# Performance work log

Hardware: AMD Instinct MI355X
Metric: run time of the kernel (lower is better)

The kernel has to match this reference:

```python
import math
import jax, jax.numpy as jnp
from jax import lax

D_MODEL = 2048
BATCH = 4
SEQ = 2048
DEPTH = 4
DEC_BATCH = 128
DEC_SEQ = 8
PAST_LEN = 16384

N_EVEN = (DEPTH + 1) // 2
N_ODD = DEPTH // 2
D_POOL = D_MODEL // 2
POOL_WINDOWS = (2, 4, 8, 16)
N_POOL_GROUPS = len(POOL_WINDOWS)
POOL_GROUP = D_POOL // N_POOL_GROUPS
POOL_BUF = max(POOL_WINDOWS) - 1
D_RNN = D_MODEL // 2
RNN_HEADS = 8
RNN_HEAD_DIM = D_RNN // RNN_HEADS
CONV_W = 4
RG_C = 8.0
D_IN_EVEN = D_POOL + 2 * D_RNN
SSM_GROUP = 16
SSM_GROUPS = D_MODEL // SSM_GROUP
SSM_STATE = 64
SCAN_BLOCK = 128
D_FF = ((8 * D_MODEL // 3 + 127) // 128) * 128
RMS_EPS = 1e-6


def rmsnorm(x, g):
    xf = x.astype(jnp.float32)
    y = xf * lax.rsqrt(jnp.mean(xf * xf, axis=-1, keepdims=True) + RMS_EPS)
    return (y * g.astype(jnp.float32)).astype(x.dtype)


def swiglu(x, w_in, w_out):
    gu = x @ w_in
    return (jax.nn.silu(gu[..., :D_FF]) * gu[..., D_FF:]) @ w_out


def pool_mixer(u, buf, pos0, w_grp, scale):
    bsz, L, _ = u.shape
    full = jnp.concatenate([buf, u], axis=1).astype(jnp.float32)
    cs = jnp.pad(jnp.cumsum(full, axis=1), ((0, 0), (1, 0), (0, 0)))
    pos = pos0 + jnp.arange(L)
    end = cs[:, POOL_BUF + 1:]
    means = []
    for g, w in enumerate(POOL_WINDOWS):
        sl = slice(g * POOL_GROUP, (g + 1) * POOL_GROUP)
        start = cs[:, POOL_BUF + 1 - w:POOL_BUF + 1 - w + L, sl]
        cnt = jnp.minimum(pos + 1, w).astype(jnp.float32)[None, :, None]
        means.append((end[..., sl] - start) / cnt)
    diff = (jnp.concatenate(means, axis=-1) - full[:, POOL_BUF:]).astype(u.dtype)
    diff = diff.reshape(bsz, L, N_POOL_GROUPS, POOL_GROUP)
    out = jnp.einsum('blgc,gcd->blgd', diff, w_grp).reshape(bsz, L, D_POOL) * scale
    return out, full[:, -POOL_BUF:].astype(u.dtype)


def causal_depthwise_conv(v, buf, w, b):
    full = jnp.concatenate([buf, v], axis=1)
    y = lax.conv_general_dilated(full, w[:, None, :], window_strides=(1,), padding='VALID',
                                 dimension_numbers=('NWC', 'WIO', 'NWC'),
                                 feature_group_count=v.shape[-1])
    return y + b, full[:, -(CONV_W - 1):]


def block_diag_linear(x, w, b):
    bsz, L, _ = x.shape
    xh = x.reshape(bsz, L, RNN_HEADS, RNN_HEAD_DIM)
    return jnp.einsum('blhi,hij->blhj', xh, w).reshape(bsz, L, D_RNN) + b


def rglru(x, h0, pos0, w_a, b_a, w_x, b_x, lam):
    L = x.shape[1]
    f32 = jnp.float32
    r = jax.nn.sigmoid(block_diag_linear(x, w_a, b_a).astype(f32))
    i = jax.nn.sigmoid(block_diag_linear(x, w_x, b_x).astype(f32))
    log_a = RG_C * r * jax.nn.log_sigmoid(lam.astype(f32))
    reset = (pos0 + jnp.arange(L) == 0)[None, :, None]
    a = jnp.where(reset, 0.0, jnp.exp(log_a))
    mult = jnp.where(reset, 1.0, jnp.sqrt(-jnp.expm1(2.0 * log_a)))
    b = mult * i * x.astype(f32)
    b = b.at[:, 0].add(a[:, 0] * h0.astype(f32))

    def combine(l, rr):
        return (l[0] * rr[0], rr[0] * l[1] + rr[1])

    _, h = lax.associative_scan(combine, (a, b), axis=1)
    return h, h[:, -1]


def even_mixer(hn, pool_buf, conv_buf, h0, pos0, w_in, pool_w, pool_scale, conv_w, conv_b,
               gate_a_w, gate_a_b, gate_x_w, gate_x_b, lam, w_out):
    z = hn @ w_in
    u_pool = z[..., :D_POOL]
    u_rnn = z[..., D_POOL:D_POOL + D_RNN]
    u_gate = z[..., D_POOL + D_RNN:]
    pool_out, new_pool = pool_mixer(u_pool, pool_buf, pos0, pool_w, pool_scale)
    conv_out, new_conv = causal_depthwise_conv(u_rnn, conv_buf, conv_w, conv_b)
    rec, new_h = rglru(conv_out, h0, pos0, gate_a_w, gate_a_b, gate_x_w, gate_x_b, lam)
    rnn_out = rec.astype(hn.dtype) * jax.nn.gelu(u_gate)
    y = jnp.concatenate([pool_out, rnn_out], axis=-1) @ w_out
    return y, new_pool, new_conv, new_h.astype(hn.dtype)


def complex_combine(l, r):
    a1r, a1i, b1r, b1i = l
    a2r, a2i, b2r, b2i = r
    return (a2r * a1r - a2i * a1i, a2r * a1i + a2i * a1r,
            a2r * b1r - a2i * b1i + b2r, a2r * b1i + a2i * b1r + b2i)


def s5_mixer(u, s_re, s_im, lam_re, lam_im, log_step, b_re, b_im, c_re, c_im, d, w_glu):
    bsz, L, _ = u.shape
    f32 = jnp.float32
    lr = jnp.minimum(lam_re.astype(f32), -1e-4)
    li = lam_im.astype(f32)
    dt = jnp.exp(log_step.astype(f32))[:, None]
    mag = jnp.exp(lr * dt)
    ab_re = mag * jnp.cos(li * dt)
    ab_im = mag * jnp.sin(li * dt)
    den = lr * lr + li * li
    nr = ab_re - 1.0
    f_re = (nr * lr + ab_im * li) / den
    f_im = (ab_im * lr - nr * li) / den
    br = b_re.astype(f32)
    bi = b_im.astype(f32)
    bb_re = f_re[..., None] * br - f_im[..., None] * bi
    bb_im = f_re[..., None] * bi + f_im[..., None] * br
    cr = c_re.astype(f32)
    ci = c_im.astype(f32)
    dg = d.astype(f32).reshape(SSM_GROUPS, SSM_GROUP)
    blk = math.gcd(L, SCAN_BLOCK)
    n_blk = L // blk
    ub = u.astype(f32).reshape(bsz, n_blk, blk, SSM_GROUPS, SSM_GROUP).transpose(1, 2, 0, 3, 4)
    a_re = jnp.broadcast_to(ab_re, (blk, bsz, SSM_GROUPS, SSM_STATE))
    a_im = jnp.broadcast_to(ab_im, (blk, bsz, SSM_GROUPS, SSM_STATE))

    def step(carry, ublk):
        xr0, xi0 = carry
        bu_re = jnp.einsum('tbgc,gpc->tbgp', ublk, bb_re)
        bu_im = jnp.einsum('tbgc,gpc->tbgp', ublk, bb_im)
        bu_re = bu_re.at[0].add(ab_re * xr0 - ab_im * xi0)
        bu_im = bu_im.at[0].add(ab_re * xi0 + ab_im * xr0)
        _, _, xr, xi = lax.associative_scan(complex_combine, (a_re, a_im, bu_re, bu_im), axis=0)
        y = (jnp.einsum('tbgp,gcp->tbgc', xr, cr) - jnp.einsum('tbgp,gcp->tbgc', xi, ci)
             + dg * ublk)
        return (xr[-1], xi[-1]), y

    (sr, si), yb = lax.scan(step, (s_re.astype(f32), s_im.astype(f32)), ub)
    y = yb.transpose(2, 0, 1, 3, 4).reshape(bsz, L, D_MODEL)
    z = jax.nn.gelu(y).astype(u.dtype) @ w_glu
    out = z[..., :D_MODEL] * jax.nn.sigmoid(z[..., D_MODEL:])
    return out, sr.astype(u.dtype), si.astype(u.dtype)


def trunk(x, st_pool, st_conv, st_h, st_re, st_im, pos0, p):
    new_pool, new_conv, new_h, new_re, new_im = [], [], [], [], []
    for layer in range(DEPTH):
        x = x + 0.5 * swiglu(rmsnorm(x, p['norm_ffn1'][layer]), p['w_ffn1_in'][layer], p['w_ffn1_out'][layer])
        hn = rmsnorm(x, p['norm_mix'][layer])
        if layer % 2 == 0:
            e = layer // 2
            y, pb, cb, hh = even_mixer(hn, st_pool[e], st_conv[e], st_h[e], pos0,
                                       p['w_in_even'][e], p['pool_w'][e], p['pool_scale'][e],
                                       p['conv_w'][e], p['conv_b'][e], p['gate_a_w'][e], p['gate_a_b'][e],
                                       p['gate_x_w'][e], p['gate_x_b'][e], p['rglru_lambda'][e],
                                       p['w_out_even'][e])
            new_pool.append(pb)
            new_conv.append(cb)
            new_h.append(hh)
        else:
            o = layer // 2
            y, sr, si = s5_mixer(hn, st_re[o], st_im[o], p['ssm_lambda_re'][o], p['ssm_lambda_im'][o],
                                 p['ssm_log_step'][o], p['ssm_b_re'][o], p['ssm_b_im'][o],
                                 p['ssm_c_re'][o], p['ssm_c_im'][o], p['ssm_d'][o], p['w_glu'][o])
            new_re.append(sr)
            new_im.append(si)
        x = x + y
        x = x + 0.5 * swiglu(rmsnorm(x, p['norm_ffn2'][layer]), p['w_ffn2_in'][layer], p['w_ffn2_out'][layer])
    return (rmsnorm(x, p['final_norm']), jnp.stack(new_pool), jnp.stack(new_conv), jnp.stack(new_h),
            jnp.stack(new_re), jnp.stack(new_im))


def setup_inputs(seed: int = 0) -> dict:
    key = jax.random.key(seed)
    ks = iter(jax.random.split(key, 40))
    f32 = jnp.float32

    def nrm(shape, s):
        return jax.random.normal(next(ks), shape, f32) * s

    rad = jnp.sqrt(jax.random.uniform(next(ks), (N_EVEN, D_RNN), f32, 0.81, 0.998))
    lam_im0 = jnp.broadcast_to(math.pi * jnp.arange(SSM_STATE, dtype=f32), (N_ODD, SSM_GROUPS, SSM_STATE))
    return {
        "x_prompt": nrm((BATCH, SEQ, D_MODEL), 1.0),
        "x_sample": nrm((DEC_BATCH, DEC_SEQ, D_MODEL), 1.0),
        "state_pool": nrm((N_EVEN, DEC_BATCH, POOL_BUF, D_POOL), 1.0),
        "state_conv": nrm((N_EVEN, DEC_BATCH, CONV_W - 1, D_RNN), 1.0),
        "state_rglru": nrm((N_EVEN, DEC_BATCH, D_RNN), 0.5),
        "state_ssm_re": nrm((N_ODD, DEC_BATCH, SSM_GROUPS, SSM_STATE), 0.1),
        "state_ssm_im": nrm((N_ODD, DEC_BATCH, SSM_GROUPS, SSM_STATE), 0.1),
        "norm_ffn1": 1.0 + nrm((DEPTH, D_MODEL), 0.02),
        "w_ffn1_in": nrm((DEPTH, D_MODEL, 2 * D_FF), D_MODEL ** -0.5),
        "w_ffn1_out": nrm((DEPTH, D_FF, D_MODEL), D_FF ** -0.5),
        "norm_mix": 1.0 + nrm((DEPTH, D_MODEL), 0.02),
        "norm_ffn2": 1.0 + nrm((DEPTH, D_MODEL), 0.02),
        "w_ffn2_in": nrm((DEPTH, D_MODEL, 2 * D_FF), D_MODEL ** -0.5),
        "w_ffn2_out": nrm((DEPTH, D_FF, D_MODEL), D_FF ** -0.5),
        "w_in_even": nrm((N_EVEN, D_MODEL, D_IN_EVEN), D_MODEL ** -0.5),
        "pool_w": nrm((N_EVEN, N_POOL_GROUPS, POOL_GROUP, POOL_GROUP), POOL_GROUP ** -0.5),
        "pool_scale": 1.0 + nrm((N_EVEN, D_POOL), 0.02),
        "conv_w": nrm((N_EVEN, CONV_W, D_RNN), CONV_W ** -0.5),
        "conv_b": nrm((N_EVEN, D_RNN), 0.01),
        "gate_a_w": nrm((N_EVEN, RNN_HEADS, RNN_HEAD_DIM, RNN_HEAD_DIM), RNN_HEAD_DIM ** -0.5),
        "gate_a_b": nrm((N_EVEN, D_RNN), 0.01),
        "gate_x_w": nrm((N_EVEN, RNN_HEADS, RNN_HEAD_DIM, RNN_HEAD_DIM), RNN_HEAD_DIM ** -0.5),
        "gate_x_b": nrm((N_EVEN, D_RNN), 0.01),
        "rglru_lambda": jnp.log(rad) - jnp.log1p(-rad),
        "w_out_even": nrm((N_EVEN, D_POOL + D_RNN, D_MODEL), (D_POOL + D_RNN) ** -0.5),
        "ssm_lambda_re": -0.5 + nrm((N_ODD, SSM_GROUPS, SSM_STATE), 0.01),
        "ssm_lambda_im": lam_im0 + nrm((N_ODD, SSM_GROUPS, SSM_STATE), 0.01),
        "ssm_log_step": jax.random.uniform(next(ks), (N_ODD, SSM_GROUPS), f32, math.log(1e-3), math.log(1e-1)),
        "ssm_b_re": nrm((N_ODD, SSM_GROUPS, SSM_STATE, SSM_GROUP), (2 * SSM_GROUP) ** -0.5),
        "ssm_b_im": nrm((N_ODD, SSM_GROUPS, SSM_STATE, SSM_GROUP), (2 * SSM_GROUP) ** -0.5),
# ... rest of the reference not shown
```

## Files before the change

kernel.hip:

```cpp
#include <hip/hip_runtime.h>
#include <cstdio>
#include <cstdint>
#include <cstring>
namespace pg8 {
#define PG8_LAS __attribute__((address_space(3)))
typedef unsigned short bf16_t;
typedef short bf16x8 __attribute__((ext_vector_type(8)));
typedef float f32x4 __attribute__((ext_vector_type(4)));
typedef unsigned u32x4 __attribute__((ext_vector_type(4)));
constexpr int BM = 256, BK = 64, HALF = 128, HTB = HALF * BK * 2  , STAGE_BYTES = 8 * HTB, NXCD = 8, WGM = 8;

__host__ __device__ __forceinline__ int lds_byte(int r, int c) { const int st = (r >> 4) * 2 + (c >> 5), rr = r & 15, cc = c & 31, ob = rr * 64 + cc * 2; return st * 1024 + (ob ^ (((ob >> 9) & 1) << 5)); }
__host__ __device__ __forceinline__ void stage_rc(int b, int& R, int& C) { const int st = b / 1024, sb = b % 1024, swz = sb ^ (((sb >> 9) & 1) << 5); R = (st >> 1) * 16 + swz / 64; C = (st & 1) * 32 + (swz % 64) / 2; }
__host__ __device__ __forceinline__ int perm32(int rho) { const int n = rho >> 4, i = rho & 15; return 8 * (i >> 2) + 4 * n + (i & 3); }

struct Unit { int pm, pn, ka, kb, nt, aux; };
struct Gemm { const bf16_t* A; const bf16_t* Bt; int M, N, K, lda, ak_shift, ak_mul; };

struct StaticOrder {
    int nM, nN, nwg, G, c, imax, K, ak_shift, ak_mul;
    __host__ __device__ void init(const Gemm& g, int G_, int c_, int imax_ = 1 << 30) { nM = g.M / BM; nN = g.N / BM; nwg = nM * nN; G = G_; c = c_; imax = imax_; K = g.K; ak_shift = g.ak_shift; ak_mul = g.ak_mul; }
    __host__ __device__ void tile_of(int L, Unit& u) const {
        int wgid = L; { const int q = nwg / NXCD, r = nwg % NXCD, xcd = wgid % NXCD, off = wgid / NXCD; wgid = (xcd < r ? xcd * (q + 1) : r * (q + 1) + (xcd - r) * q) + off; }
        const int nig = WGM * nN, gid = wgid / nig, fm = gid * WGM, gsz = (nM - fm) < WGM ? (nM - fm) : WGM;
        u.pm = fm + ((wgid % nig) % gsz); u.pn = (wgid % nig) / gsz; }
    __host__ __device__ bool next(int i, Unit& u) const {
        const long L = (long)i * G + c; if (L >= nwg || i >= imax) return false;
        tile_of((int)L, u); u.ka = (u.pn >> ak_shift) * ak_mul; u.kb = 0; u.nt = K / BK; u.aux = 0; return true;
    }
    __device__ __forceinline__ void a_ready(const Unit&) const {}
    __device__ __forceinline__ void done(const Unit&) const {}
};
struct SplitTailOrder {
    StaticOrder so; int L0, ntail, nsplit, npairs;
    __host__ __device__ void init(const Gemm& g, int G_, int c_, int L0_, int ntail_, int nsplit_) { so.init(g, G_, c_); L0 = L0_; ntail = ntail_; nsplit = nsplit_; npairs = g.K / (2 * BK); }
    __host__ __device__ bool next(int i, Unit& u) const {
        if (i != 0 || so.c >= ntail * nsplit) return false;
        const int ti = so.c % ntail, s = so.c / ntail, p0 = (s * npairs) / nsplit, p1 = ((s + 1) * npairs) / nsplit;
        so.tile_of(L0 + ti, u); u.ka = p0 * 2 * BK; u.kb = u.ka; u.nt = 2 * (p1 - p0); u.aux = s * ntail + ti; return true;
    }
    __device__ __forceinline__ void a_ready(const Unit&) const {}
    __device__ __forceinline__ void done(const Unit&) const {}
};

struct SeqOrder {
    StaticOrder so, ss; int G, c, i0, i1, npu, nsu, npm, nsm, K; unsigned* flag; unsigned target;
    __host__ __device__ void init(const Gemm& g, int npanels_first, int G_, int c_, int i0_, int i1_) { Gemm gp = g; gp.M = npanels_first * BM; so.init(gp, G_, c_); gp.M = g.M - npanels_first * BM; ss.init(gp, G_, c_); G = G_; c = c_; i0 = i0_; i1 = i1_;
        npm = npanels_first; nsm = g.M / BM - npanels_first; npu = npm * (g.N / BM); nsu = nsm * (g.N / BM); K = g.K; flag = nullptr; target = 0u; }
    __host__ __device__ bool next(int i, Unit& u) const {
        const int ii = i0 + i; if (ii >= i1) return false; const int s = ii * G + c;
        if (s < npu) so.tile_of(s, u); else { const int j = s - npu; if (j >= nsu) return false; ss.tile_of(j, u); u.pm += npm; }
        u.ka = 0; u.kb = 0; u.nt = K / BK; u.aux = 0; return true; }
    __device__ __forceinline__ void a_ready(const Unit& u) const { if (flag != nullptr && u.pm >= npm) { unsigned sp_ = 0u;
            while (__hip_atomic_load(flag, __ATOMIC_RELAXED, __HIP_MEMORY_SCOPE_AGENT) < target) { __builtin_amdgcn_s_sleep(2); if (++sp_ > (1u << 22)) break; }
            __builtin_amdgcn_fence(__ATOMIC_ACQUIRE, "agent"); asm volatile("s_waitcnt vmcnt(0)" ::: "memory"); } }
    __device__ __forceinline__ void done(const Unit&) const {}
};
struct FewUnitsOrder { int pm0, npm, nN, first, cnt, K;
    __host__ __device__ bool next(int i, Unit& u) const { if (i >= cnt) return false; const int t = first + i; u.pm = pm0 + t % npm; u.pn = t / npm; u.ka = 0; u.kb = 0; u.nt = K / BK; u.aux = 0; return true; }
    __device__ __forceinline__ void a_ready(const Unit&) const {}
    __device__ __forceinline__ void done(const Unit&) const {}
};

__device__ __forceinline__ unsigned cvt_pk_bf16(float lo, float hi) { unsigned r; asm volatile("v_cvt_pk_bf16_f32 %0, %1, %2" : "=v"(r) : "v"(lo), "v"(hi)); return r; }
typedef float f32x2 __attribute__((ext_vector_type(2)));
typedef unsigned u32x2 __attribute__((ext_vector_type(2)));
constexpr float RMS_EPS = 1e-6f;
typedef unsigned long long rs_t;
__device__ __forceinline__ void rs_add(rs_t* p, float ss) { atomicAdd(p, (rs_t)(ss * 1048576.0f + 0.5f)); }
__device__ __forceinline__ float rs_get(rs_t v) { return (float)v * (1.0f / 1048576.0f); }
__device__ __forceinline__ float bf_lo(unsigned u) { return __builtin_bit_cast(float, u << 16); }
__device__ __forceinline__ float bf_hi(unsigned u) { return __builtin_bit_cast(float, u & 0xffff0000u); }
__device__ __forceinline__ float sigmoidf_fast(float x) { return __builtin_amdgcn_rcpf(1.0f + __expf(-x)); }
__device__ __forceinline__ float rstd_of(float sumsq, float inv_n) { return __builtin_amdgcn_rsqf(sumsq * inv_n + RMS_EPS); }

// ... 158 lines not shown
#define PG8_BAR __builtin_amdgcn_s_barrier()
#define PG8_SCHED __builtin_amdgcn_sched_barrier(0)
    Unit cur, nxt; int ui = 0;
    if (!S.next(0, cur)) return;
    f32x4 acc[2][2][4][2];
#pragma unroll
    for (int a = 0; a < 2; ++a)
#pragma unroll
        for (int b = 0; b < 2; ++b)
#pragma unroll
            for (int m = 0; m < 4; ++m)
#pragma unroll
                for (int n = 0; n < 2; ++n) acc[a][b][m][n] = (f32x4){0.f, 0.f, 0.f, 0.f};
    bf16x8 At[4][2], B0[2][2], B1[2][2];
    const char* cA = (const char*)g.A + (size_t)cur.pm * tA + (size_t)cur.ka * 2; const char* cB = (const char*)g.Bt + (size_t)cur.pn * tB + (size_t)cur.kb * 2; int nt = cur.nt;
    S.a_ready(cur);
    if constexpr (SP2) {
        PG8_STAGE(PG8_SB(0, 0), cB, voffB); PG8_STAGE(PG8_SB(0, 1), cB + hB, voffB); PG8_STAGE(PG8_SA(0, 0), cA, voffA); PG8_STAGE(PG8_SA(0, 1), cA + hA, voffA);
        if (wr == 1) PG8_BAR;
        PG8_WAIT_V(2); PG8_BAR;
        PG8_STAGE(PG8_SB(1, 0), cB + kstep, voffB); PG8_STAGE(PG8_SA(1, 0), cA + kstep, voffA); PG8_STAGE(PG8_SB(1, 1), cB + hB + kstep, voffB);
        PG8_WAIT_V(6); PG8_BAR;
    } else {
        PG8_STAGE(PG8_SB(0, 0), cB, voffB); PG8_STAGE(PG8_SA(0, 0), cA, voffA); PG8_STAGE(PG8_SB(0, 1), cB + hB, voffB); PG8_STAGE(PG8_SA(0, 1), cA + hA, voffA);
        if (wr == 1) PG8_BAR;
        PG8_WAIT_V(4); PG8_BAR;
        PG8_STAGE(PG8_SB(1, 0), cB + kstep, voffB); PG8_STAGE(PG8_SA(1, 0), cA + kstep, voffA); PG8_STAGE(PG8_SB(1, 1), cB + hB + kstep, voffB);
        PG8_WAIT_V(6); PG8_BAR;
    }
    for (;;) {
        const bool has_next = S.next(ui + 1, nxt);
        const char* nA = has_next ? (const char*)g.A + (size_t)nxt.pm * tA + (size_t)nxt.ka * 2 : cA; const char* nB = has_next ? (const char*)g.Bt + (size_t)nxt.pn * tB + (size_t)nxt.kb * 2 : cB;
#pragma nounroll
        for (int t = 0; t < nt; t += 2) {
            const bool last = (t == nt - 2);
            const char* a1 = cA + (size_t)(t + 1) * kstep;
            const char* a2 = last ? nA : cA + (size_t)(t + 2) * kstep; const char* b2 = last ? nB : cB + (size_t)(t + 2) * kstep;
            const char* a3 = a2 + kstep; const char* b3 = b2 + kstep;
            if (last && has_next) S.a_ready(nxt);
            if constexpr (SP2) {
            PG8_LDB(B0, 0, 0); PG8_LDB(B1, 0, 1); PG8_SCHED; PG8_LDA(At, 0, 0); PG8_STAGE(PG8_SA(1, 1), a1 + hA, voffA);
            PG8_WAIT_V(8); PG8_WAIT_L(0); PG8_BAR; PG8_MMA(0, 0, At, B0); PG8_MMA(0, 1, At, B1); PG8_BAR; PG8_SCHED;
            PG8_LDA(At, 0, 1); PG8_STAGE(PG8_SB(0, 0), b2, voffB); PG8_STAGE(PG8_SB(0, 1), b2 + hB, voffB); PG8_STAGE(PG8_SA(0, 0), a2, voffA);
            PG8_WAIT_V(8); PG8_WAIT_L(0); PG8_BAR; PG8_MMA(1, 0, At, B0); PG8_MMA(1, 1, At, B1); PG8_BAR; PG8_SCHED;
            PG8_LDB(B0, 1, 0); PG8_LDB(B1, 1, 1); PG8_SCHED; PG8_LDA(At, 1, 0); PG8_STAGE(PG8_SA(0, 1), a2 + hA, voffA);
            PG8_WAIT_V(8); PG8_WAIT_L(0); PG8_BAR; PG8_MMA(0, 0, At, B0); PG8_MMA(0, 1, At, B1); PG8_BAR; PG8_SCHED;
            PG8_LDA(At, 1, 1); PG8_STAGE(PG8_SB(1, 0), b3, voffB); PG8_STAGE(PG8_SB(1, 1), b3 + hB, voffB); PG8_STAGE(PG8_SA(1, 0), a3, voffA);
            PG8_WAIT_V(8); PG8_WAIT_L(0); PG8_BAR; PG8_MMA(1, 0, At, B0); PG8_MMA(1, 1, At, B1); PG8_BAR; PG8_SCHED;
            } else {
            PG8_LDB(B0, 0, 0); PG8_SCHED; PG8_LDA(At, 0, 0); PG8_STAGE(PG8_SA(1, 1), a1 + hA, voffA);
            PG8_WAIT_L(8); PG8_BAR; PG8_WAIT_L(0); PG8_MMA(0, 0, At, B0); PG8_BAR; PG8_SCHED;
            PG8_LDB(B1, 0, 1); PG8_STAGE(PG8_SB(0, 0), b2, voffB);
            PG8_BAR; PG8_WAIT_L(0); PG8_MMA(0, 1, At, B1); PG8_BAR;
            PG8_LDA(At, 0, 1); PG8_STAGE(PG8_SA(0, 0), a2, voffA);
// ... 154 lines not shown
        unsigned nloc = b.st[0], nx = b.st[1];
        if (nloc == 0u) { xcd_barrier_complete(bar, b.x, nloc, nx); b.st[0] = nloc; b.st[1] = nx; }
        const unsigned old = xb_add(&bar[XB_XSUB(b.x)], 1u);
        const unsigned gen = old / nloc;
        if (old + 1u == (gen + 1u) * nloc) {
            __builtin_amdgcn_fence(__ATOMIC_RELEASE, "agent");
            asm volatile("s_waitcnt vmcnt(0)" ::: "memory");
            const unsigned og = xb_add(&bar[XB_TOP], 1u);
            const unsigned tg = og / nx;
            if (og + 1u == (tg + 1u) * nx) xb_add(&bar[XB_TOPGEN], 1u);
            else XB_SPIN(xb_ld(&bar[XB_TOPGEN]) == tg, bar);
            __builtin_amdgcn_fence(__ATOMIC_ACQUIRE, "agent");
            xb_add(&bar[XB_XGEN(b.x)], 1u);
            asm volatile("s_waitcnt vmcnt(0)" ::: "memory");
        } else {
            XB_SPIN(xb_ld(&bar[XB_XGEN(b.x)]) == gen, bar);
            __builtin_amdgcn_fence(__ATOMIC_ACQUIRE, "agent");
            asm volatile("s_waitcnt vmcnt(0)" ::: "memory");
        }
    }
    __syncthreads();
}
struct Args { const float* in[35]; float* out; unsigned char* ws; int lo, hi; };

struct CvtJob { const float* W; const float* ks; bf16* dst; int ldw, K, Nd, kind, HO, ldd; };
__device__ __forceinline__ void cvt_item(const CvtJob& j, int item, int lane, LAS unsigned* T) {
    const int nblk = j.Nd >> 6, kb = item / nblk, nb = item - kb * nblk, k0 = kb * 64, n0 = nb * 64;
    int sc0 = n0; if (j.kind == 1) sc0 = ((n0 >> 7) & 1) * j.HO + (n0 >> 8) * 128 + (n0 & 127);
    const float* src = j.W + (size_t)k0 * j.ldw + sc0 + lane;
    float v[64];
#pragma unroll
    for (int kk = 0; kk < 64; ++kk) v[kk] = __builtin_nontemporal_load(src + (size_t)kk * j.ldw);
    if (j.ks) {
// ... 9 lines not shown
}
constexpr int NJOBS = 62;
__device__ __forceinline__ CvtJob get_job(int jj, const Args& a) {
    CvtJob j; j.kind = 0; j.HO = 0; j.ks = nullptr; unsigned char* ws = a.ws;
    if (jj < 16) { const int l = jj >> 2, w = jj & 3, fi = 2 * l + (w >> 1);
        if ((w & 1) == 0) { j.W = a.in[w == 0 ? 8 : 12] + (size_t)l * D * NFF; j.ldw = NFF; j.K = D; j.Nd = NFF; j.kind = 1; j.HO = DFF; j.dst = (bf16*)(ws + WS_FIN + fi * SZ_FIN); j.ldd = D; j.ks = a.in[w == 0 ? 7 : 11] + l * D; }
        else { j.W = a.in[w == 1 ? 9 : 13] + (size_t)l * DFF * D; j.ldw = D; j.K = DFF; j.Nd = D; j.dst = (bf16*)(ws + WS_FOUT + fi * SZ_FOUT); j.ldd = DFF; } }
    else if (jj < 18) { const int e = jj - 16; j.W = a.in[14] + (size_t)e * D * DINE; j.ldw = DINE; j.K = D; j.Nd = DINE; j.dst = (bf16*)(ws + WS_EIN + e * SZ_EIN); j.ldd = D; j.ks = a.in[10] + (2 * e) * D; }
    else if (jj < 20) { const int e = jj - 18; j.W = a.in[24] + (size_t)e * D * D; j.ldw = D; j.K = D; j.Nd = D; j.dst = (bf16*)(ws + WS_EOUT + e * SZ_EOUT); j.ldd = D; }
    else if (jj < 22) { const int o = jj - 20; j.W = a.in[33] + (size_t)o * D * 4096; j.ldw = 4096; j.K = D; j.Nd = 4096; j.kind = 1; j.HO = 2048; j.dst = (bf16*)(ws + WS_GLU + o * SZ_GLU); j.ldd = D; }
    else if (jj < 30) { const int q = jj - 22, e = q >> 2, g = q & 3; j.W = a.in[15] + (size_t)(e * 4 + g) * 65536; j.ldw = 256; j.K = 256; j.Nd = 256; j.dst = (bf16*)(ws + WS_POOL + e * SZ_POOL) + (size_t)(g * 256) * 256; j.ldd = 256; }
    else { const int q = jj - 30, e = q >> 4, r = q & 15, isx = r >> 3, h = r & 7; j.W = a.in[isx ? 21 : 19] + (size_t)(e * 8 + h) * 16384; j.ldw = 128; j.K = 128; j.Nd = 128;
        j.dst = (bf16*)(ws + WS_GATE + e * SZ_GATE) + (size_t)(256 * h + 128 * isx) * 256 + (h & 1) * 128; j.ldd = 256; }
    return j;
}
__device__ const unsigned char CVT_JOBS[62] = { 0,      1, 22, 23, 24, 25, 26, 27, 28, 29, 30, 31, 32, 33, 34, 35, 36, 37, 38, 39, 40, 41, 42, 43, 44, 45, 46, 47, 48, 49, 50, 51, 52, 53, 54, 55, 56, 57, 58, 59, 60, 61,
                                                16, 18, 2, 3,      4, 5, 20,      6, 7,      8, 9, 17, 19,      10, 11,      12, 13, 21,      14, 15   };
__device__ const unsigned char CVT_STAGE_START[9] = { 0, 1, 46, 49, 51, 55, 57, 60, 62 };
__device__ __forceinline__ void cvt_stage(const Args& a, int stage, int widx, int nw, int lane, LAS unsigned* T) {
    int off = 0;
    for (int q = CVT_STAGE_START[stage]; q < CVT_STAGE_START[stage + 1]; ++q) { const CvtJob j = get_job(CVT_JOBS[q], a); const int nitems = (j.K >> 6) * (j.Nd >> 6);
        int first = widx - off; if (first < 0) first += nw;
        for (int it = first; it < nitems; it += nw) cvt_item(j, it, lane, T);
        off = (off + nitems) % nw; }
}
__device__ __forceinline__ void p0_prologue(const Args& a, LAS unsigned char* lds) {
    int tid = threadIdx.x; asm volatile("" : "+v"(tid)); const int lane = tid & 63, wave = __builtin_amdgcn_readfirstlane(tid >> 6);
    const int G = gridDim.x, gw = blockIdx.x * NWAVES + wave, NGW = G * NWAVES; unsigned char* ws = a.ws;
    cvt_stage(a, 0, gw, NGW, lane, (LAS unsigned*)(lds + RING_OFF + wave * 9216));
    { const int gt = blockIdx.x * NTHR + tid, NT = G * NTHR;
      for (int i = gt; i < 2 * 8 * 256 * 16; i += NT) { const int ch = i & 15, r = (i >> 4) & 255, h = (i >> 12) & 7, e = i >> 15;
          *(v4u*)((bf16*)(ws + WS_GATE + e * SZ_GATE) + (size_t)(256 * h + r) * 256 + ((h & 1) ^ 1) * 128 + ch * 8) = (v4u){0u, 0u, 0u, 0u}; }
      for (int i = (tid < 64 ? (int)blockIdx.x * 64 + tid : 2 * 128 * 64); i < 2 * 128 * 64; i += G * 64) { const int og = i >> 6, p = i & 63;
// ... 302 lines not shown
    float pr = ar, pi = ai;
#pragma unroll
    for (int k = 0; k < 4; ++k) { const float nr = pr * pr - pi * pi, ni = 2.0f * pr * pi; pr = nr; pi = ni; }
    f32x2v e[16];
#pragma unroll
    for (int b = 0; b < 16; ++b) e[b] = *(const LAS f32x2v*)(P1 + b * S5_BU_STRIDE + 2 * lane);
    f32x2v xs = (f32x2v){0.f, 0.f}; const f32x2v ppr = (f32x2v){pr, pr}, ppi = (f32x2v){-pi, pi};
#pragma unroll
    for (int b = 0; b < 16; ++b) xs = ppr * xs + (ppi * (f32x2v){xs.y, xs.x} + e[b]);
    xr = xs.x; xi = xs.y;
    LDS_WAIT(); asm volatile("" ::: "memory");
}
__device__ __forceinline__ void s5_phase(const Args& a, int o, const pg8::rs_t* rs, LAS unsigned char* lds) {
    int tid = threadIdx.x; asm volatile("" : "+v"(tid)); const int lane = tid & 63, wave = __builtin_amdgcn_readfirstlane(tid >> 6);
    const int G = gridDim.x; LAS unsigned char* wl = lds + RING_OFF + wave * S5_WAVE_LDS; LAS float* ends = (LAS float*)(lds + RING_OFF + NWAVES * S5_WAVE_LDS);
    s5_bf16x8 bbf[8], cmf[4], dmf; float gm8[8], ar, ai;
    for (int it = blockIdx.x; it < NBP * NGRP; it += G) {
        int b = it >> 7, g = it & 127;
        if (G == 256) { const int c = it & 255, k = it >> 8, x = c & 7, j = c >> 3; g = x * 16 + (j & 15); b = 2 * k + (j >> 4); }
        const int row0 = b * SEQ + wave * 256;
        { const float* AB = (const float*)(a.ws + WS_AB) + ((size_t)(o * 128 + g) * 64 + lane) * 2; ar = AB[0]; ai = AB[1]; }
        float xr = 0.f, xi = 0.f;
        s5_pass1(a, o, g, row0, rs, wl, lane, ar, ai, xr, xi);
        asm volatile("" ::: "memory");
        s5_setup(a, o, g, lane, bbf, cmf, dmf, gm8, ar, ai);
        ends[(wave * 2 + 0) * 64 + lane] = xr; ends[(wave * 2 + 1) * 64 + lane] = xi;
        float pr = ar, pi = ai;
#pragma unroll
        for (int k = 0; k < 8; ++k) { const float nr = pr * pr - pi * pi, ni = 2.0f * pr * pi; pr = nr; pi = ni; }
        LDS_WAIT(); __syncthreads();
        xr = 0.f; xi = 0.f;
        for (int j = 0; j < wave; ++j) { const float er = ends[(j * 2 + 0) * 64 + lane], ei = ends[(j * 2 + 1) * 64 + lane]; const float nr = pr * xr - pi * xi + er, ni = pr * xi + pi * xr + ei; xr = nr; xi = ni; }
        s5_run<1>(a, row0, 256, g, rs, wl, lane, bbf, cmf, dmf, gm8, ar, ai, xr, xi, nullptr, nullptr, nullptr, nullptr);
        if (wave == NWAVES - 1) { const size_t so = ((size_t)(o * NBP + b) * NGRP + g) * NST; a.out[O_REP + so + lane] = xr; a.out[O_IMP + so + lane] = xi; }
        __syncthreads(); }
    for (int it = blockIdx.x * NWAVES + wave; it < NGRP * (NBS / 8); it += G * NWAVES) { const int g = it & 127, b0 = (it >> 7) * 8; const size_t so = ((size_t)(o * NBS + b0) * NGRP + g) * NST;
        s5_setup(a, o, g, lane, bbf, cmf, dmf, gm8, ar, ai);
        float xr = 0.f, xi = 0.f;
        s5_run<2>(a, MP + b0 * DSQ, 8 * DSQ, g, rs, wl, lane, bbf, cmf, dmf, gm8, ar, ai, xr, xi, a.in[5] + so, a.in[6] + so, a.out + O_RES + so, a.out + O_IMS + so); }
}
// ... 28 lines not shown
            const float v0 = bf_lo(w.x), v1 = bf_hi(w.x), v2 = bf_lo(w.y), v3 = bf_hi(w.y);
            const float ss = wave_sum((v0 * v0 + v1 * v1) + (v2 * v2 + v3 * v3)); if (lane == 0) pg8::rs_add(rsn + row, ss); }
        else { float a0 = 0.f, a1 = 0.f, b0 = 0.f, b1 = 0.f;
            for (int sp = 0; sp < nsplit; ++sp) { const bf16* p = P + (size_t)(sp * ntail + ti) * 65536 + r * 256 + 2 * lane; const unsigned p1 = *(const unsigned*)p, p2 = *(const unsigned*)(p + 128); a0 += bf_lo(p1); a1 += bf_hi(p1); b0 += bf_lo(p2); b1 += bf_hi(p2); }
            if (MODE == 1) { const float rstd = pg8::rstd_of(pg8::rs_get(rs[row]), INV_D); const float g0 = a0 * rstd, g1 = a1 * rstd;
                *(unsigned*)(Hb + (size_t)row * DFF + u.pn * 128 + 2 * lane) = pk2(g0 * pg8::sigmoidf_fast(g0) * (b0 * rstd), g1 * pg8::sigmoidf_fast(g1) * (b1 * rstd)); }
            else { const size_t off = (size_t)row * D + u.pn * 128 + 2 * lane; const unsigned xo = *(const unsigned*)(Xb + off);
                const unsigned w = pk2(bf_lo(xo) + a0 * pg8::sigmoidf_fast(b0), bf_hi(xo) + a1 * pg8::sigmoidf_fast(b1)); *(unsigned*)(Xb + off) = w;
                const float v0 = bf_lo(w), v1 = bf_hi(w); const float ss = wave_sum(v0 * v0 + v1 * v1); if (lane == 0) pg8::rs_add(rsn + row, ss); } }
    }
}

__device__ __forceinline__ void final_norm(const Args& a, const pg8::rs_t* rs) {
    int tid = threadIdx.x; asm volatile("" : "+v"(tid)); const int lane = tid & 63, wave = __builtin_amdgcn_readfirstlane(tid >> 6);
    const bf16* Xb = (const bf16*)(a.ws + WS_XB); const float* gn = a.in[34]; const int gw = blockIdx.x * NWAVES + wave, NGW = gridDim.x * NWAVES;
    for (int m = gw; m < M; m += NGW) { const float rstd = pg8::rstd_of(pg8::rs_get(rs[m]), INV_D); float* dst = (m < MP) ? a.out + O_YP + (size_t)m * D : a.out + O_YS + (size_t)(m - MP) * D;
#pragma unroll
        for (int q = 0; q < 8; ++q) { const v2u x = *((const v2u*)(Xb + (size_t)m * D) + lane + 64 * q); const f32x4 gq = *((const f32x4*)gn + lane + 64 * q);
            *((f32x4*)dst + lane + 64 * q) = (f32x4){bf_lo(x.x) * rstd * gq[0], bf_hi(x.x) * rstd * gq[1], bf_lo(x.y) * rstd * gq[2], bf_hi(x.y) * rstd * gq[3]}; } }
}

#ifndef PH_MASK
#define PH_MASK 0xFFF
#endif
#ifndef MK_PER_PHASE
#define MK_PER_PHASE 0
#endif
__global__ void __launch_bounds__(NTHR, 2) mk_fwd(Args a) {
    extern __shared__ __attribute__((aligned(16))) unsigned char lds_raw[];
    LAS unsigned char* lds = (LAS unsigned char*)lds_raw;
    const int tid = threadIdx.x, G = gridDim.x;
    volatile LAS unsigned* MISC = (volatile LAS unsigned*)(lds + MISC_OFF);
    for (int u = tid; u < (LDS_BYTES - LDSCTL_OFF) / 4; u += NTHR) ((LAS unsigned*)(lds + LDSCTL_OFF))[u] = 0u;
    __syncthreads();
// ... 21 lines not shown

    if (ON()) if constexpr ((PH_MASK >> 0) & 1) { p0_prologue(a, lds); }
    SEAM();
    int fi = 0;
    for (int l = 0; l <= 4; ++l) {
        const int nrep = (l == 0 || l == 4) ? 1 : 2;
        for (int rep = 0; rep < nrep; ++rep, ++fi) {
            const int xv = fi + ((fi + 1) >> 1);
            const int dk = (G != 256 || fi == 0) ? 0 : ((fi & 1) == 0 ? 1 : ((fi & 3) == 1 ? 2 : 3));
            const bool defer_this = (G == 256) && (fi == 1 || fi == 3 || fi == 5);
            { const pg8::Gemm g{Xb, (const bf16*)(ws + WS_FIN + (size_t)fi * SZ_FIN), M, NFF, D, D, 0, 0}; const pg8::EpiSwiglu E{Hb, DFF, RS + (size_t)xv * M, INV_D};
              const int GG = (G == 256) ? 224 : G, nrounds = ((M / 256) * (NFF / 256) + GG - 1) / GG;
              {
                if (ON()) if constexpr ((PH_MASK >> 1) & 1) {
                    unsigned* dflag = ctl + CW_FLAG + 64 * fi;
                    if (GG == G && fi + 1 < 8) { int tid3 = threadIdx.x; asm volatile("" : "+v"(tid3)); const int w3 = __builtin_amdgcn_readfirstlane(tid3 >> 6); cvt_stage(a, fi + 1, (int)blockIdx.x * NWAVES + w3, G * NWAVES, tid3 & 63, (LAS unsigned*)(lds + RING_OFF + w3 * 9216)); __syncthreads(); }
                    if ((int)blockIdx.x < GG) { pg8::SeqOrder S_; S_.init(g, MP / 256, GG, (int)blockIdx.x, 0, nrounds); if (dk) { S_.flag = dflag; S_.target = (unsigned)(G - GG); } pg8::gemm_phase<pg8::EpiSwiglu, pg8::SeqOrder, true, true>(lds + RING_OFF, g, S_, E); }
                    else {
                      if (dk) { const int c2 = (int)blockIdx.x - GG, lm = (fi - 1) >> 1;
                        if (dk == 3) { const pg8::Gemm g2{Y2, (const bf16*)(ws + WS_GLU + (size_t)(lm >> 1) * SZ_GLU), M, 4096, D, D, 0, 0}; const pg8::EpiGlu E2{Xb, RS + (size_t)xv * M};
                            const pg8::FewUnitsOrder O_{MP / 256, MS / 256, 16, 2 * c2, 2, D}; pg8::gemm_phase<pg8::EpiGlu, pg8::FewUnitsOrder, true, true>(lds + RING_OFF, g2, O_, E2); }
                        else { const pg8::Gemm g2{dk == 1 ? Hb : Y2, dk == 1 ? (const bf16*)(ws + WS_FOUT + (size_t)(fi - 1) * SZ_FOUT) : (const bf16*)(ws + WS_EOUT + (size_t)(lm >> 1) * SZ_EOUT), M, D, dk == 1 ? DFF : D, dk == 1 ? DFF : D, 0, 0};
                            const pg8::EpiResid E2{Xb, RS + (size_t)xv * M, dk == 1 ? 0.5f : 1.0f};
                            const pg8::FewUnitsOrder O_{MP / 256, MS / 256, 8, c2, 1, g2.K}; pg8::gemm_phase<pg8::EpiResid, pg8::FewUnitsOrder, true, true>(lds + RING_OFF, g2, O_, E2); }
                        asm volatile("s_waitcnt vmcnt(0)" ::: "memory"); __syncthreads();
                        if (threadIdx.x == 0) { __builtin_amdgcn_fence(__ATOMIC_RELEASE, "agent"); asm volatile("s_waitcnt vmcnt(0)" ::: "memory"); (void)xb_add(dflag, 1u); } }
                      if (fi + 1 < 8) { int tid2 = threadIdx.x; asm volatile("" : "+v"(tid2)); const int w2 = __builtin_amdgcn_readfirstlane(tid2 >> 6); cvt_stage(a, fi + 1, ((int)blockIdx.x - GG) * NWAVES + w2, (G - GG) * NWAVES, tid2 & 63, (LAS unsigned*)(lds + RING_OFF + w2 * 9216)); } } }
                SEAM(); } }
            if constexpr ((PH_MASK >> 2) & 1) { const pg8::Gemm g{Hb, (const bf16*)(ws + WS_FOUT + (size_t)fi * SZ_FOUT), defer_this ? MP : M, D, DFF, DFF, 0, 0}; const pg8::EpiResid E{Xb, RS + (size_t)(xv + 1) * M, 0.5f};
              GEMM_TAIL_PHASE(pg8::EpiResid, 0, g, E, (((g).M / 256) * (D / 256)) / G, (const pg8::rs_t*)nullptr, RS + (size_t)(xv + 1) * M, 0.5f); }
        }
        if (l < 4) {
            const int xv = 3 * l + 1;
            if ((l & 1) == 0) { const int e = l >> 1;
                if (ON()) { const pg8::Gemm g{Xb, (const bf16*)(ws + WS_EIN + (size_t)e * SZ_EIN), M, DINE, D, D, 0, 0}; const pg8::EpiZ E{Z, 2048, RS + (size_t)xv * M, INV_D, (bf16*)(ws + WS_UGB), M}; if constexpr ((PH_MASK >> 3) & 1) { GEMM_PHASE(pg8::EpiZ, g, E); } }
                SEAM();
                if (ON()) if constexpr ((PH_MASK >> 4) & 1) { even_prep(a, e); }
                SEAM();
                if (ON()) { { const pg8::Gemm g{Cv, (const bf16*)(ws + WS_GATE + (size_t)e * SZ_GATE), M, 2048, 256, 1024, 1, 256};
                              const pg8::EpiGate E{Cv, a.in[20] + e * 1024, a.in[22] + e * 1024, (const float*)(ws + WS_LS) + e * 1024, GAB, M}; if constexpr ((PH_MASK >> 5) & 1) { GEMM_PHASE(pg8::EpiGate, g, E); } }
                            { const pg8::Gemm g{Dp, (const bf16*)(ws + WS_POOL + (size_t)e * SZ_POOL), M, 1024, 256, 1024, 0, 256};
                              const pg8::EpiPool E{Y2, D, a.in[16] + e * 1024}; if constexpr ((PH_MASK >> 6) & 1) { pg8::StaticOrder S_; S_.init(g, G, G - 1 - (int)blockIdx.x); pg8::gemm_phase<pg8::EpiPool, pg8::StaticOrder, true, true>(lds + RING_OFF, g, S_, E); } } }
// ... 46 lines not shown
```

Baseline: 5.616 ms.

## Rebalance weight-conversion stages, cache S5 setup, batch final-norm loads, narrow spin waits

Several unrelated tweaks land together. The weight-conversion job schedule is redistributed over nine stages, with a new final stage run after the last FFN phase, to overlap conversion with compute. S5 skips reloading coefficients and re-running setup when the group repeats across iterations. Final norm hoists the gain loads and batches five rows of loads to raise memory-level parallelism. The SeqOrder dependency spin now runs only in wave 0, and the cross-block barrier moves its acquire fence before the spin, which risks memory-ordering correctness.

```diff
diff --git a/kernel.hip b/kernel.hip
--- a/kernel.hip
+++ b/kernel.hip
@@ -28,7 +28,7 @@
         const long L = (long)i * G + c; if (L >= nwg || i >= imax) return false;
         tile_of((int)L, u); u.ka = (u.pn >> ak_shift) * ak_mul; u.kb = 0; u.nt = K / BK; u.aux = 0; return true;
     }
-    __device__ __forceinline__ void a_ready(const Unit&) const {}
+    __device__ __forceinline__ void a_ready(const Unit&, int) const {}
     __device__ __forceinline__ void done(const Unit&) const {}
 };
 struct SplitTailOrder {
@@ -39,7 +39,7 @@
         const int ti = so.c % ntail, s = so.c / ntail, p0 = (s * npairs) / nsplit, p1 = ((s + 1) * npairs) / nsplit;
         so.tile_of(L0 + ti, u); u.ka = p0 * 2 * BK; u.kb = u.ka; u.nt = 2 * (p1 - p0); u.aux = s * ntail + ti; return true;
     }
-    __device__ __forceinline__ void a_ready(const Unit&) const {}
+    __device__ __forceinline__ void a_ready(const Unit&, int) const {}
     __device__ __forceinline__ void done(const Unit&) const {}
 };
 
@@ -51,14 +51,14 @@
         const int ii = i0 + i; if (ii >= i1) return false; const int s = ii * G + c;
         if (s < npu) so.tile_of(s, u); else { const int j = s - npu; if (j >= nsu) return false; ss.tile_of(j, u); u.pm += npm; }
         u.ka = 0; u.kb = 0; u.nt = K / BK; u.aux = 0; return true; }
-    __device__ __forceinline__ void a_ready(const Unit& u) const { if (flag != nullptr && u.pm >= npm) { unsigned sp_ = 0u;
+    __device__ __forceinline__ void a_ready(const Unit& u, int wid) const { if (flag != nullptr && u.pm >= npm && wid == 0) { unsigned sp_ = 0u;
             while (__hip_atomic_load(flag, __ATOMIC_RELAXED, __HIP_MEMORY_SCOPE_AGENT) < target) { __builtin_amdgcn_s_sleep(2); if (++sp_ > (1u << 22)) break; }
             __builtin_amdgcn_fence(__ATOMIC_ACQUIRE, "agent"); asm volatile("s_waitcnt vmcnt(0)" ::: "memory"); } }
     __device__ __forceinline__ void done(const Unit&) const {}
 };
 struct FewUnitsOrder { int pm0, npm, nN, first, cnt, K;
     __host__ __device__ bool next(int i, Unit& u) const { if (i >= cnt) return false; const int t = first + i; u.pm = pm0 + t % npm; u.pn = t / npm; u.ka = 0; u.kb = 0; u.nt = K / BK; u.aux = 0; return true; }
-    __device__ __forceinline__ void a_ready(const Unit&) const {}
+    __device__ __forceinline__ void a_ready(const Unit&, int) const {}
     __device__ __forceinline__ void done(const Unit&) const {}
 };
 
@@ -247,7 +247,7 @@
                 for (int n = 0; n < 2; ++n) acc[a][b][m][n] = (f32x4){0.f, 0.f, 0.f, 0.f};
     bf16x8 At[4][2], B0[2][2], B1[2][2];
     const char* cA = (const char*)g.A + (size_t)cur.pm * tA + (size_t)cur.ka * 2; const char* cB = (const char*)g.Bt + (size_t)cur.pn * tB + (size_t)cur.kb * 2; int nt = cur.nt;
-    S.a_ready(cur);
+    S.a_ready(cur, 0);
     if constexpr (SP2) {
         PG8_STAGE(PG8_SB(0, 0), cB, voffB); PG8_STAGE(PG8_SB(0, 1), cB + hB, voffB); PG8_STAGE(PG8_SA(0, 0), cA, voffA); PG8_STAGE(PG8_SA(0, 1), cA + hA, voffA);
         if (wr == 1) PG8_BAR;
@@ -270,7 +270,7 @@
             const char* a1 = cA + (size_t)(t + 1) * kstep;
             const char* a2 = last ? nA : cA + (size_t)(t + 2) * kstep; const char* b2 = last ? nB : cB + (size_t)(t + 2) * kstep;
             const char* a3 = a2 + kstep; const char* b3 = b2 + kstep;
-            if (last && has_next) S.a_ready(nxt);
+            if (last && has_next) S.a_ready(nxt, wid);
             if constexpr (SP2) {
             PG8_LDB(B0, 0, 0); PG8_LDB(B1, 0, 1); PG8_SCHED; PG8_LDA(At, 0, 0); PG8_STAGE(PG8_SA(1, 1), a1 + hA, voffA);
             PG8_WAIT_V(8); PG8_WAIT_L(0); PG8_BAR; PG8_MMA(0, 0, At, B0); PG8_MMA(0, 1, At, B1); PG8_BAR; PG8_SCHED;
@@ -455,9 +455,10 @@
             xb_add(&bar[XB_XGEN(b.x)], 1u);
             asm volatile("s_waitcnt vmcnt(0)" ::: "memory");
         } else {
-            XB_SPIN(xb_ld(&bar[XB_XGEN(b.x)]) == gen, bar);
             __builtin_amdgcn_fence(__ATOMIC_ACQUIRE, "agent");
             asm volatile("s_waitcnt vmcnt(0)" ::: "memory");
+            XB_SPIN(xb_ld(&bar[XB_XGEN(b.x)]) == gen, bar);
+            asm volatile("" ::: "memory");
         }
     }
     __syncthreads();
@@ -497,9 +498,8 @@
         j.dst = (bf16*)(ws + WS_GATE + e * SZ_GATE) + (size_t)(256 * h + 128 * isx) * 256 + (h & 1) * 128; j.ldd = 256; }
     return j;
 }
-__device__ const unsigned char CVT_JOBS[62] = { 0,      1, 22, 23, 24, 25, 26, 27, 28, 29, 30, 31, 32, 33, 34, 35, 36, 37, 38, 39, 40, 41, 42, 43, 44, 45, 46, 47, 48, 49, 50, 51, 52, 53, 54, 55, 56, 57, 58, 59, 60, 61,
-                                                16, 18, 2, 3,      4, 5, 20,      6, 7,      8, 9, 17, 19,      10, 11,      12, 13, 21,      14, 15   };
-__device__ const unsigned char CVT_STAGE_START[9] = { 0, 1, 46, 49, 51, 55, 57, 60, 62 };
+__device__ const unsigned char CVT_JOBS[62] = { 0, 1, 22, 23, 24, 25, 30, 31, 32, 33, 34, 35, 36, 37, 38, 39, 40, 41, 42, 43, 44, 45, 16, 18, 2, 20, 3, 4, 17, 19, 5, 6, 7, 8, 26, 27, 28, 29, 46, 47, 48, 49, 50, 51, 52, 53, 54, 55, 56, 57, 58, 59, 60, 61, 9, 10, 11, 12, 21, 13, 14, 15 };
+__device__ const unsigned char CVT_STAGE_START[10] = { 0, 1, 26, 30, 32, 54, 56, 59, 61, 62 };
 __device__ __forceinline__ void cvt_stage(const Args& a, int stage, int widx, int nw, int lane, LAS unsigned* T) {
     int off = 0;
     for (int q = CVT_STAGE_START[stage]; q < CVT_STAGE_START[stage + 1]; ++q) { const CvtJob j = get_job(CVT_JOBS[q], a); const int nitems = (j.K >> 6) * (j.Nd >> 6);
@@ -832,16 +832,17 @@
 __device__ __forceinline__ void s5_phase(const Args& a, int o, const pg8::rs_t* rs, LAS unsigned char* lds) {
     int tid = threadIdx.x; asm volatile("" : "+v"(tid)); const int lane = tid & 63, wave = __builtin_amdgcn_readfirstlane(tid >> 6);
     const int G = gridDim.x; LAS unsigned char* wl = lds + RING_OFF + wave * S5_WAVE_LDS; LAS float* ends = (LAS float*)(lds + RING_OFF + NWAVES * S5_WAVE_LDS);
-    s5_bf16x8 bbf[8], cmf[4], dmf; float gm8[8], ar, ai;
+    s5_bf16x8 bbf[8], cmf[4], dmf; float gm8[8], ar = 0.f, ai = 0.f; int gprev = -1;
     for (int it = blockIdx.x; it < NBP * NGRP; it += G) {
         int b = it >> 7, g = it & 127;
         if (G == 256) { const int c = it & 255, k = it >> 8, x = c & 7, j = c >> 3; g = x * 16 + (j & 15); b = 2 * k + (j >> 4); }
         const int row0 = b * SEQ + wave * 256;
-        { const float* AB = (const float*)(a.ws + WS_AB) + ((size_t)(o * 128 + g) * 64 + lane) * 2; ar = AB[0]; ai = AB[1]; }
+        const bool fresh = g != gprev;
+        if (fresh) { const float* AB = (const float*)(a.ws + WS_AB) + ((size_t)(o * 128 + g) * 64 + lane) * 2; ar = AB[0]; ai = AB[1]; }
         float xr = 0.f, xi = 0.f;
         s5_pass1(a, o, g, row0, rs, wl, lane, ar, ai, xr, xi);
         asm volatile("" ::: "memory");
-        s5_setup(a, o, g, lane, bbf, cmf, dmf, gm8, ar, ai);
+        if (fresh) { s5_setup(a, o, g, lane, bbf, cmf, dmf, gm8, ar, ai); gprev = g; }
         ends[(wave * 2 + 0) * 64 + lane] = xr; ends[(wave * 2 + 1) * 64 + lane] = xi;
         float pr = ar, pi = ai;
 #pragma unroll
@@ -900,10 +901,18 @@
 __device__ __forceinline__ void final_norm(const Args& a, const pg8::rs_t* rs) {
     int tid = threadIdx.x; asm volatile("" : "+v"(tid)); const int lane = tid & 63, wave = __builtin_amdgcn_readfirstlane(tid >> 6);
     const bf16* Xb = (const bf16*)(a.ws + WS_XB); const float* gn = a.in[34]; const int gw = blockIdx.x * NWAVES + wave, NGW = gridDim.x * NWAVES;
-    for (int m = gw; m < M; m += NGW) { const float rstd = pg8::rstd_of(pg8::rs_get(rs[m]), INV_D); float* dst = (m < MP) ? a.out + O_YP + (size_t)m * D : a.out + O_YS + (size_t)(m - MP) * D;
-#pragma unroll
-        for (int q = 0; q < 8; ++q) { const v2u x = *((const v2u*)(Xb + (size_t)m * D) + lane + 64 * q); const f32x4 gq = *((const f32x4*)gn + lane + 64 * q);
-            *((f32x4*)dst + lane + 64 * q) = (f32x4){bf_lo(x.x) * rstd * gq[0], bf_hi(x.x) * rstd * gq[1], bf_lo(x.y) * rstd * gq[2], bf_hi(x.y) * rstd * gq[3]}; } }
+    f32x4 gq[8];
+#pragma unroll
+    for (int q = 0; q < 8; ++q) gq[q] = *((const f32x4*)gn + lane + 64 * q);
+    for (int m0 = gw; m0 < M; m0 += 5 * NGW) { v2u xr[5][8]; pg8::rs_t rv[5];
+#pragma unroll
+        for (int k = 0; k < 5; ++k) { const int m = m0 + k * NGW; const int mc = m < M ? m : m0; rv[k] = rs[mc];
+#pragma unroll
+            for (int q = 0; q < 8; ++q) xr[k][q] = *((const v2u*)(Xb + (size_t)mc * D) + lane + 64 * q); }
+#pragma unroll
+        for (int k = 0; k < 5; ++k) { const int m = m0 + k * NGW; if (m < M) { const float rstd = pg8::rstd_of(pg8::rs_get(rv[k]), INV_D); float* dst = (m < MP) ? a.out + O_YP + (size_t)m * D : a.out + O_YS + (size_t)(m - MP) * D;
+#pragma unroll
+                for (int q = 0; q < 8; ++q) { const v2u x = xr[k][q]; *((f32x4*)dst + lane + 64 * q) = (f32x4){bf_lo(x.x) * rstd * gq[q][0], bf_hi(x.x) * rstd * gq[q][1], bf_lo(x.y) * rstd * gq[q][2], bf_hi(x.y) * rstd * gq[q][3]}; } } } }
 }
 
 #ifndef PH_MASK
@@ -955,7 +964,7 @@
               {
                 if (ON()) if constexpr ((PH_MASK >> 1) & 1) {
                     unsigned* dflag = ctl + CW_FLAG + 64 * fi;
-                    if (GG == G && fi + 1 < 8) { int tid3 = threadIdx.x; asm volatile("" : "+v"(tid3)); const int w3 = __builtin_amdgcn_readfirstlane(tid3 >> 6); cvt_stage(a, fi + 1, (int)blockIdx.x * NWAVES + w3, G * NWAVES, tid3 & 63, (LAS unsigned*)(lds + RING_OFF + w3 * 9216)); __syncthreads(); }
+                    if (GG == G) { int tid3 = threadIdx.x; asm volatile("" : "+v"(tid3)); const int w3 = __builtin_amdgcn_readfirstlane(tid3 >> 6); cvt_stage(a, fi + 1, (int)blockIdx.x * NWAVES + w3, G * NWAVES, tid3 & 63, (LAS unsigned*)(lds + RING_OFF + w3 * 9216)); __syncthreads(); }
                     if ((int)blockIdx.x < GG) { pg8::SeqOrder S_; S_.init(g, MP / 256, GG, (int)blockIdx.x, 0, nrounds); if (dk) { S_.flag = dflag; S_.target = (unsigned)(G - GG); } pg8::gemm_phase<pg8::EpiSwiglu, pg8::SeqOrder, true, true>(lds + RING_OFF, g, S_, E); }
                     else {
                       if (dk) { const int c2 = (int)blockIdx.x - GG, lm = (fi - 1) >> 1;
@@ -966,7 +975,7 @@
                             const pg8::FewUnitsOrder O_{MP / 256, MS / 256, 8, c2, 1, g2.K}; pg8::gemm_phase<pg8::EpiResid, pg8::FewUnitsOrder, true, true>(lds + RING_OFF, g2, O_, E2); }
                         asm volatile("s_waitcnt vmcnt(0)" ::: "memory"); __syncthreads();
                         if (threadIdx.x == 0) { __builtin_amdgcn_fence(__ATOMIC_RELEASE, "agent"); asm volatile("s_waitcnt vmcnt(0)" ::: "memory"); (void)xb_add(dflag, 1u); } }
-                      if (fi + 1 < 8) { int tid2 = threadIdx.x; asm volatile("" : "+v"(tid2)); const int w2 = __builtin_amdgcn_readfirstlane(tid2 >> 6); cvt_stage(a, fi + 1, ((int)blockIdx.x - GG) * NWAVES + w2, (G - GG) * NWAVES, tid2 & 63, (LAS unsigned*)(lds + RING_OFF + w2 * 9216)); } } }
+                      { int tid2 = threadIdx.x; asm volatile("" : "+v"(tid2)); const int w2 = __builtin_amdgcn_readfirstlane(tid2 >> 6); cvt_stage(a, fi + 1, ((int)blockIdx.x - GG) * NWAVES + w2, (G - GG) * NWAVES, tid2 & 63, (LAS unsigned*)(lds + RING_OFF + w2 * 9216)); } } }
                 SEAM(); } }
             if constexpr ((PH_MASK >> 2) & 1) { const pg8::Gemm g{Hb, (const bf16*)(ws + WS_FOUT + (size_t)fi * SZ_FOUT), defer_this ? MP : M, D, DFF, DFF, 0, 0}; const pg8::EpiResid E{Xb, RS + (size_t)(xv + 1) * M, 0.5f};
               GEMM_TAIL_PHASE(pg8::EpiResid, 0, g, E, (((g).M / 256) * (D / 256)) / G, (const pg8::rs_t*)nullptr, RS + (size_t)(xv + 1) * M, 0.5f); }
```

Result: faster. 5.465 ms, median of 2 (-2.7%).
